# Kernel tuning notes

Hardware: AMD Instinct MI355X
Metric: run time of the kernel (lower is better)

## Reference

```python
"""One layer of a hybrid diffusion / flow-matching backbone (parallel head groups:
bidirectional chunked GLA + short gated convolution, macaron SwiGLU pair, adaLN
modulation, context as an un-noised prefix of the same trunk), run for two
groups of requests sharing the same weights.

Inputs:
  x_prompt  (BATCH, SEQ, D_MODEL)          context tokens of new requests
  x_sample  (DEC_BATCH, DEC_SEQ, D_MODEL)  noisy latent tokens (grid, GRID_W columns)
  state_gla (DEC_BATCH, DEPTH, 2, GLA_HEADS, GLA_DK, GLA_DV)
            cached final context GLA states per layer, [forward, backward]
  c         (DEC_BATCH, D_MODEL)           conditioning vectors of the latent requests
  weights (see setup_inputs)
Output tuple (y_prompt, y_sample, new_state_gla):
  y_prompt      (BATCH, SEQ, D_MODEL)
  y_sample      (DEC_BATCH, DEC_SEQ, D_MODEL)
  new_state_gla (BATCH, DEPTH, 2, GLA_HEADS, GLA_DK, GLA_DV)
"""
import jax, jax.numpy as jnp
from jax import lax
import numpy as np

D_MODEL = 1024
BATCH = 32
SEQ = 256
DEPTH = 1
DEC_BATCH = 4
DEC_SEQ = 2048

GRID_W = 64
GLA_WIDTH = 512
GLA_HEADS = 4
GLA_DK = 64
GLA_DV = 128
QK_W = GLA_HEADS * GLA_DK
GLA_LOWRANK = 16
GLA_TAU = 16.0
GLA_CHUNK = 64
CONV_WIDTH = 512
CONV_K = 3
MIX_WIDTH = GLA_WIDTH + CONV_WIDTH
D_FF = 2816
N_MOD = 9
EPS = 1e-6
SPLITS = [QK_W, QK_W, GLA_WIDTH, GLA_WIDTH, GLA_LOWRANK, GLA_LOWRANK, CONV_WIDTH, CONV_WIDTH, CONV_WIDTH]
IN_COLS = sum(SPLITS)
SPLIT_IDX = list(np.cumsum(SPLITS)[:-1])


def rmsnorm(x, g):
    xf = x.astype(jnp.float32)
    y = xf * lax.rsqrt(jnp.mean(xf * xf, axis=-1, keepdims=True) + EPS)
    return (y * g.astype(jnp.float32)).astype(x.dtype)


def ada_mod(cvec, w, b):
    return (jax.nn.silu(cvec) @ w + b).reshape(cvec.shape[0], N_MOD, D_MODEL)


def swiglu(h, w1, w3, w2):
    return (jax.nn.silu(h @ w1) * (h @ w3)) @ w2


def conv3_centred(u, w):
    up = jnp.pad(u, [(0, 0)] * (u.ndim - 2) + [(1, 1), (0, 0)])
    return w[0] * up[..., :-2, :] + w[1] * up[..., 1:-1, :] + w[2] * up[..., 2:, :]


def gla_chunked(q, k, v, log_a, s0):
    b, h, l, _ = q.shape
    dv = v.shape[-1]
    n = l // GLA_CHUNK

    def to_chunks(t):
        return jnp.moveaxis(t.reshape(b, h, n, GLA_CHUNK, t.shape[-1]), 2, 0)

    mask = jnp.tril(jnp.ones((GLA_CHUNK, GLA_CHUNK), bool))[:, :, None]

    def step(s, inp):
        qc, kc, vc, ac = inp
        cum = jnp.cumsum(ac, axis=2)
        o_inter = jnp.einsum('bhtd,bhde->bhte', qc * jnp.exp(cum), s)
        diff = cum[:, :, :, None, :] - cum[:, :, None, :, :]
        decay = jnp.where(mask, jnp.exp(jnp.where(mask, diff, 0.0)), 0.0)
        scores = jnp.einsum('bhtd,bhsd,bhtsd->bhts', qc, kc, decay)
        o_intra = jnp.einsum('bhts,bhse->bhte', scores, vc)
        total = cum[:, :, -1:, :]
        s_new = jnp.exp(total[:, :, 0, :])[..., None] * s + jnp.einsum(
            'bhsd,bhse->bhde', kc * jnp.exp(total - cum), vc)
        return s_new, o_inter + o_intra

    s_fin, o = lax.scan(step, s0, (to_chunks(q), to_chunks(k), to_chunks(v), to_chunks(log_a)))
    return jnp.moveaxis(o, 0, 2).reshape(b, h, l, dv), s_fin


def heads(t, dh):
    b, l, _ = t.shape
    return jnp.transpose(t.reshape(b, l, GLA_HEADS, dh), (0, 2, 1, 3)).astype(jnp.float32)


def mixer(h, w_in, w_decay, b_decay, gla_norm, conv_w, w_out, s0_f, s0_b, rows):
    b, l, _ = h.shape
    proj = h @ w_in
    q, k, v, g, lr_f, lr_b, cb, cc, ch = jnp.split(proj, SPLIT_IDX, axis=-1)
    qh = heads(q, GLA_DK) * (GLA_DK ** -0.5)
    kh = heads(k, GLA_DK)
    vh = heads(v, GLA_DV)
    la_f = heads(jax.nn.log_sigmoid((lr_f @ w_decay[0] + b_decay[0]).astype(jnp.float32)) / GLA_TAU, GLA_DK)
    la_b = heads(jax.nn.log_sigmoid((lr_b @ w_decay[1] + b_decay[1]).astype(jnp.float32)) / GLA_TAU, GLA_DK)
    o_f, s_f = gla_chunked(qh, kh, vh, la_f, s0_f.astype(jnp.float32))
    fl = lambda t: jnp.flip(t, axis=2)
    o_b, s_b = gla_chunked(fl(qh), fl(kh), fl(vh), fl(la_b), s0_b.astype(jnp.float32))
    o = o_f + fl(o_b)
    o = o * lax.rsqrt(jnp.mean(o * o, axis=-1, keepdims=True) + EPS)
    o = jnp.transpose(o, (0, 2, 1, 3)).reshape(b, l, GLA_WIDTH) * gla_norm.astype(jnp.float32)
    o_gla = (o * jax.nn.silu(g.astype(jnp.float32))).astype(h.dtype)
    u = cc * ch
    if rows is None:
        cu = conv3_centred(u, conv_w)
    else:
        cu = conv3_centred(u.reshape(b, rows, GRID_W, CONV_WIDTH), conv_w).reshape(b, l, CONV_WIDTH)
    o_conv = cb * cu
    return jnp.concatenate([o_gla, o_conv], axis=-1) @ w_out, s_f, s_b


def block(x, mods, s0_f, s0_b, rows, norm_ffn1, w1_ffn1, w3_ffn1, w2_ffn1, norm_mix, w_in,
          w_decay, b_decay, gla_norm, conv_w, w_out, norm_ffn2, w1_ffn2, w3_ffn2, w2_ffn2):
    m = lambda i: mods[:, i, None, :]
    h = rmsnorm(x, norm_ffn1) * (1.0 + m(1)) + m(0)
    x = x + 0.5 * m(2) * swiglu(h, w1_ffn1, w3_ffn1, w2_ffn1)
    h = rmsnorm(x, norm_mix) * (1.0 + m(4)) + m(3)
    mix, s_f, s_b = mixer(h, w_in, w_decay, b_decay, gla_norm, conv_w, w_out, s0_f, s0_b, rows)
    x = x + m(5) * mix
    h = rmsnorm(x, norm_ffn2) * (1.0 + m(7)) + m(6)
    x = x + 0.5 * m(8) * swiglu(h, w1_ffn2, w3_ffn2, w2_ffn2)
    return x, s_f, s_b


def setup_inputs(seed: int = 0) -> dict:
    key = jax.random.key(seed)
    ks = jax.random.split(key, 32)
    nrm = lambda i, shape, s: jax.random.normal(ks[i], shape, jnp.float32) * s
    gain = lambda i, shape: 1.0 + 0.05 * jax.random.normal(ks[i], shape, jnp.float32)
    return {
        "x_prompt": nrm(0, (BATCH, SEQ, D_MODEL), 1.0),
        "x_sample": nrm(1, (DEC_BATCH, DEC_SEQ, D_MODEL), 1.0),
        "state_gla": nrm(2, (DEC_BATCH, DEPTH, 2, GLA_HEADS, GLA_DK, GLA_DV), 0.5),
        "c": nrm(3, (DEC_BATCH, D_MODEL), 1.0),
        "c_ctx": nrm(4, (D_MODEL,), 1.0),
        "w_ada": nrm(5, (DEPTH, D_MODEL, N_MOD * D_MODEL), D_MODEL ** -0.5),
        "b_ada": nrm(6, (DEPTH, N_MOD * D_MODEL), 0.02),
        "norm_ffn1": gain(7, (DEPTH, D_MODEL)),
        "w1_ffn1": nrm(8, (DEPTH, D_MODEL, D_FF), D_MODEL ** -0.5),
        "w3_ffn1": nrm(9, (DEPTH, D_MODEL, D_FF), D_MODEL ** -0.5),
        "w2_ffn1": nrm(10, (DEPTH, D_FF, D_MODEL), D_FF ** -0.5),
        "norm_mix": gain(11, (DEPTH, D_MODEL)),
        "w_in": nrm(12, (DEPTH, D_MODEL, IN_COLS), D_MODEL ** -0.5),
        "w_decay": nrm(13, (DEPTH, 2, GLA_LOWRANK, QK_W), GLA_LOWRANK ** -0.5),
        "b_decay": nrm(14, (DEPTH, 2, QK_W), 0.1),
        "gla_norm": gain(15, (DEPTH, GLA_WIDTH)),
        "conv_w": nrm(16, (DEPTH, CONV_K, CONV_WIDTH), CONV_K ** -0.5),
        "w_out": nrm(17, (DEPTH, MIX_WIDTH, D_MODEL), MIX_WIDTH ** -0.5),
        "norm_ffn2": gain(18, (DEPTH, D_MODEL)),
        "w1_ffn2": nrm(19, (DEPTH, D_MODEL, D_FF), D_MODEL ** -0.5),
        "w3_ffn2": nrm(20, (DEPTH, D_MODEL, D_FF), D_MODEL ** -0.5),
        "w2_ffn2": nrm(21, (DEPTH, D_FF, D_MODEL), D_FF ** -0.5),
        "final_norm": gain(22, (D_MODEL,)),
    }


def reference(x_prompt, x_sample, state_gla, c, c_ctx, w_ada, b_ada, norm_ffn1, w1_ffn1, w3_ffn1,
              w2_ffn1, norm_mix, w_in, w_decay, b_decay, gla_norm, conv_w, w_out, norm_ffn2,
              w1_ffn2, w3_ffn2, w2_ffn2, final_norm):
    rows = x_sample.shape[1] // GRID_W
    xp, xs = x_prompt, x_sample
    new_states = []
    for l in range(DEPTH):
        lw = (norm_ffn1[l], w1_ffn1[l], w3_ffn1[l], w2_ffn1[l], norm_mix[l], w_in[l], w_decay[l],
              b_decay[l], gla_norm[l], conv_w[l], w_out[l], norm_ffn2[l], w1_ffn2[l], w3_ffn2[l], w2_ffn2[l])
        mod_ctx = ada_mod(c_ctx[None, :], w_ada[l], b_ada[l])
        zeros = jnp.zeros((xp.shape[0], GLA_HEADS, GLA_DK, GLA_DV), jnp.float32)
        xp, s_f, s_b = block(xp, mod_ctx, zeros, zeros, None, *lw)
        new_states.append(jnp.stack([s_f, s_b], axis=1))
        mod_lat = ada_mod(c, w_ada[l], b_ada[l])
        xs, _, _ = block(xs, mod_lat, state_gla[:, l, 0], state_gla[:, l, 1], rows, *lw)
    y_prompt = rmsnorm(xp, final_norm)
    y_sample = rmsnorm(xs, final_norm)
    new_state_gla = jnp.stack(new_states, axis=1)
    return (y_prompt, y_sample, new_state_gla)
```

## Files before the change

kernel.hip:

```cpp
#include <hip/hip_runtime.h>
#include <hip/hip_cooperative_groups.h>
#include <cstdio>
#include <cstdint>
namespace cg = cooperative_groups;
namespace pg8 {
#define PG8_LAS __attribute__((address_space(3)))
typedef unsigned short bf16_t;
typedef short bf16x8 __attribute__((ext_vector_type(8)));
typedef float f32x4 __attribute__((ext_vector_type(4)));
typedef unsigned u32x4 __attribute__((ext_vector_type(4)));
constexpr int BM = 256, BK = 64, HALF = 128, HTB = HALF * BK * 2  , STAGE_BYTES = 8 * HTB, NXCD = 8, WGM = 8;

__host__ __device__ __forceinline__ int lds_byte(int r, int c) { const int st = (r >> 4) * 2 + (c >> 5), rr = r & 15, cc = c & 31, ob = rr * 64 + cc * 2; return st * 1024 + (ob ^ (((ob >> 9) & 1) << 5)); }
__host__ __device__ __forceinline__ void stage_rc(int b, int& R, int& C) { const int st = b / 1024, sb = b % 1024, swz = sb ^ (((sb >> 9) & 1) << 5); R = (st >> 1) * 16 + swz / 64; C = (st & 1) * 32 + (swz % 64) / 2; }
__host__ __device__ __forceinline__ int perm32(int rho) { const int n = rho >> 4, i = rho & 15; return 8 * (i >> 2) + 4 * n + (i & 3); }

struct Unit { int pm, pn; };
struct Gemm { const bf16_t* A; const bf16_t* Bt; int M, N, K; };

struct StaticOrder {
    int nM, nN, nwg, G, c;
    __host__ __device__ void init(int M, int N, int G_, int c_) { nM = M / BM; nN = N / BM; nwg = nM * nN; G = G_; c = c_; }
    __host__ __device__ bool next(int i, Unit& u) const {
        const long L = (long)i * G + c; if (L >= nwg) return false;
// ... 334 lines not shown
#pragma unroll
        for (int j = 0; j < 4; ++j) { v[j] = xr[64 * j]; s += (v[j].x * v[j].x + v[j].y * v[j].y) + (v[j].z * v[j].z + v[j].w * v[j].w); }
        const float rstd = rsqrtf(wave_sum(s) * (1.f / DM) + EPS);
        unsigned long long* o8 = (unsigned long long*)(H + (size_t)m * DM) + lane;
#pragma unroll
        for (int j = 0; j < 4; ++j) {
            const f32x4 g = gp[64 * j], a = sc[64 * j], b = sh[64 * j];
            const f32x4 y = (v[j] * rstd * g) * (a + 1.f) + b;
            o8[64 * j] = (unsigned long long)pk2(y.x, y.y) | ((unsigned long long)pk2(y.z, y.w) << 32);
        }
    }
}
__device__ __forceinline__ void phase_final_norm(float* X, const float* gain, int gw, int NGW, int lane) {
    for (int m = gw; m < NTOK; m += NGW) {
        f32x4* xr = (f32x4*)(X + (size_t)m * DM) + lane;
        const f32x4* gp = (const f32x4*)gain + lane;
        f32x4 v[4]; float s = 0.f;
#pragma unroll
        for (int j = 0; j < 4; ++j) { v[j] = xr[64 * j]; s += (v[j].x * v[j].x + v[j].y * v[j].y) + (v[j].z * v[j].z + v[j].w * v[j].w); }
        const float rstd = rsqrtf(wave_sum(s) * (1.f / DM) + EPS);
#pragma unroll
        for (int j = 0; j < 4; ++j) xr[64 * j] = v[j] * rstd * gp[64 * j];
    }
}

constexpr int G_LR = 0, G_WD = 8192, G_BD = 16384, G_PT = 16896, G_CUM = 18944;
constexpr int G_QK = 51712;
constexpr int G_VT = 88576;
constexpr int G_SC = 107008;
constexpr int G_SSQ = 116224;
constexpr int G_ST = 0;
constexpr int RS = 72;

__device__ __forceinline__ void gla_cum(LAS unsigned char* L, const bf16* PROJ, const float* w_decay, const float* b_decay, int row0, int h, int tid) {
    LAS float* LR = (LAS float*)(L + G_LR); LAS float* WD = (LAS float*)(L + G_WD); LAS float* BD = (LAS float*)(L + G_BD);
    LAS float* PT = (LAS float*)(L + G_PT); LAS float* CUM = (LAS float*)(L + G_CUM);
    { const int t = tid >> 3, part = tid & 7;
      const v2u raw = *(const v2u*)(PROJ + (size_t)(row0 + t) * NINP + PC_LR + 4 * part);
      LAS float* dst = LR + ((part >> 2) * 64 + t) * 16 + (part & 3) * 4;
      dst[0] = bflo(raw.x); dst[1] = bfhi(raw.x); dst[2] = bflo(raw.y); dst[3] = bfhi(raw.y); }
    { const int idx = tid * 4, dir = idx >> 10, j = (idx >> 6) & 15, d = idx & 63;
      *(LAS f32x4*)(WD + idx) = *(const f32x4*)(w_decay + dir * 4096 + j * 256 + h * 64 + d); }
    if (tid < 128) BD[tid] = b_decay[(tid >> 6) * 256 + h * 64 + (tid & 63)];
    __syncthreads();
    const int d = tid & 63, dir = (tid >> 6) & 1, part = tid >> 7;
    {
        float wreg[16];
#pragma unroll
        for (int j = 0; j < 16; ++j) wreg[j] = WD[dir * 1024 + j * 64 + d];
        const float bias = BD[dir * 64 + d];
        float run = 0.f;
#pragma unroll
        for (int i = 0; i < 16; ++i) {
            const int t = dir == 0 ? part * 16 + i : part * 16 + 15 - i;
            const LAS float* lr = LR + (dir * 64 + t) * 16;
            float x = bias;
#pragma unroll
            for (int j = 0; j < 16; ++j) x += lr[j] * wreg[j];
            const float la = (fminf(x, 0.f) - log1pf(expf(-fabsf(x)))) * (1.f / 16.f);
            run += la; CUM[(dir * 64 + t) * 64 + d] = run;
        }
        PT[(dir * 4 + part) * 64 + d] = run;
    }
    __syncthreads();
    {
        float off = 0.f;
#pragma unroll
        for (int p = 0; p < 4; ++p) { const float v = PT[(dir * 4 + p) * 64 + d]; if (dir == 0 ? p < part : p > part) off += v; }
#pragma unroll
        for (int i = 0; i < 16; ++i) CUM[(dir * 64 + part * 16 + i) * 64 + d] += off;
    }
    __syncthreads();
}
__device__ __forceinline__ void gla_load_vt(LAS unsigned char* L, const bf16* PROJ, int row0, int h, int tid) {
    LAS bf16* VT = (LAS bf16*)(L + G_VT);
    const int s = tid >> 3, e0 = (tid & 7) * 16;
    const v4u* src = (const v4u*)(PROJ + (size_t)(row0 + s) * NINP + PC_V + h * 128 + e0);
    const v4u a = src[0], b = src[1];
    const unsigned w[8] = {a.x, a.y, a.z, a.w, b.x, b.y, b.z, b.w};
#pragma unroll
    for (int i = 0; i < 8; ++i) { VT[(e0 + 2 * i) * RS + s] = (bf16)(w[i] & 0xffffu); VT[(e0 + 2 * i + 1) * RS + s] = (bf16)(w[i] >> 16); }
}
#define MFMA16(a, b, c) __builtin_amdgcn_mfma_f32_16x16x32_bf16((a), (b), (c), 0, 0, 0)
#define LDFRAG(base, row, kk) (*(const LAS bf16x8*)((base) + (row) * RS + (kk) * 32 + fq * 8))

__device__ __forceinline__ void phase_gla_local(LAS unsigned char* L, const bf16* PROJ, const float* w_decay, const float* b_decay, float* STATE, float* TOT, int tid) {
    const int wave = tid >> 6, lane = tid & 63, fr = lane & 15, fq = lane >> 4;
    LAS float* CUM = (LAS float*)(L + G_CUM); LAS bf16* KT = (LAS bf16*)(L + G_QK); LAS bf16* VT = (LAS bf16*)(L + G_VT);
    for (int unit = blockIdx.x; unit < 1024; unit += gridDim.x) {
        const int gc = unit >> 2, h = unit & 3, row0 = gc * 64;
        gla_cum(L, PROJ, w_decay, b_decay, row0, h, tid);
        { const int s = tid >> 3, d0 = (tid & 7) * 8;
          const v4u kr = *(const v4u*)(PROJ + (size_t)(row0 + s) * NINP + PC_K + h * 64 + d0);
          const unsigned w[4] = {kr.x, kr.y, kr.z, kr.w};
#pragma unroll
          for (int i = 0; i < 8; ++i) {
              const int d = d0 + i; const float k = (i & 1) ? bfhi(w[i >> 1]) : bflo(w[i >> 1]);
              const float tf = CUM[(63) * 64 + d], tb = CUM[(64 + 0) * 64 + d];
              const float cf = CUM[s * 64 + d], cb = CUM[(64 + s) * 64 + d];
              const unsigned pf = pk2(k * expf(tf - cf), 0.f), pb = pk2(k * expf(tb - cb), 0.f);
              KT[(d) * RS + s] = (bf16)(pf & 0xffffu); KT[(64 + d) * RS + s] = (bf16)(pb & 0xffffu);
          } }
        gla_load_vt(L, PROJ, row0, h, tid);
        if (tid < 128) { const int dir = tid >> 6, d = tid & 63; TOT[(size_t)((gc * 4 + h) * 2 + dir) * 64 + d] = dir == 0 ? CUM[63 * 64 + d] : CUM[64 * 64 + d]; }
        __syncthreads();
        { const int dir = wave >> 2, dt = wave & 3;
          const bf16x8 q0 = LDFRAG(KT, dir * 64 + dt * 16 + fr, 0), q1 = LDFRAG(KT, dir * 64 + dt * 16 + fr, 1);
          float* dst = STATE + (size_t)((gc * 4 + h) * 2 + dir) * 8192 + (dt * 16 + fr) * 128 + 4 * fq;
#pragma unroll
          for (int i = 0; i < 8; ++i) {
              const bf16x8 p0 = LDFRAG(VT, i * 16 + fr, 0), p1 = LDFRAG(VT, i * 16 + fr, 1);
              f32x4 acc = {0.f, 0.f, 0.f, 0.f};
              acc = MFMA16(p0, q0, acc); acc = MFMA16(p1, q1, acc);
              *(f32x4*)(dst + i * 16) = acc;
          } }
        __syncthreads();
    }
}

__device__ __forceinline__ void scan_chain(int item, bool sample, float* STATE, const float* TOT, const float* state_in, float* new_state) {
    const int e4 = item & 31, d = (item >> 5) & 63, dir = (item >> 11) & 1, h = (item >> 12) & 3, seq = item >> 14;
    const int N = sample ? 32 : 4, gc0 = sample ? 128 + 32 * seq : 4 * seq;
    f32x4 S = {0.f, 0.f, 0.f, 0.f};
    const size_t sidx = (size_t)((seq * 2 + dir) * 4 + h) * 8192 + d * 128 + e4 * 4;
    if (sample) S = *(const f32x4*)(state_in + sidx);
    for (int st = 0; st < N; st += 4) {
        f32x4 loc[4]; float a[4]; float* p[4];
#pragma unroll
        for (int i = 0; i < 4; ++i) {
            const int c = dir == 0 ? st + i : N - 1 - (st + i); const size_t g = (size_t)((gc0 + c) * 4 + h) * 2 + dir;
            p[i] = STATE + g * 8192 + d * 128 + e4 * 4; loc[i] = *(const f32x4*)p[i]; a[i] = TOT[g * 64 + d];
        }
#pragma unroll
        for (int i = 0; i < 4; ++i) { *(f32x4*)p[i] = S; S = S * expf(a[i]) + loc[i]; }
    }
    if (!sample) *(f32x4*)(new_state + sidx) = S;
}
__device__ __forceinline__ void phase_scan(float* STATE, const float* TOT, const float* state_in, float* new_state, int gtid, int nthr) {
    for (int v = gtid; v < 131072; v += nthr) {
        if (v < 65536) { scan_chain(v, true, STATE, TOT, state_in, new_state); scan_chain(v, false, STATE, TOT, state_in, new_state); }
        else { for (int i = 0; i < 7; ++i) scan_chain(65536 + i * 65536 + (v - 65536), false, STATE, TOT, state_in, new_state); }
    }
}

__device__ __forceinline__ void phase_gla_out(LAS unsigned char* L, const bf16* PROJ, const float* w_decay, const float* b_decay, const float* STATE,
                                              const float* gla_norm, const float* conv_w, bf16* MIX, int tid) {
    const int wave = tid >> 6, lane = tid & 63, fr = lane & 15, fq = lane >> 4;
    LAS float* CUM = (LAS float*)(L + G_CUM);
    LAS bf16* QF = (LAS bf16*)(L + G_QK); LAS bf16* KF = QF + 64 * RS; LAS bf16* QB = KF + 64 * RS; LAS bf16* KB = QB + 64 * RS;
    LAS bf16* VT = (LAS bf16*)(L + G_VT); LAS bf16* SC = (LAS bf16*)(L + G_SC); LAS float* SSQ = (LAS float*)(L + G_SSQ);
    LAS bf16* STF = (LAS bf16*)(L + G_ST); LAS bf16* STB = STF + 128 * RS;
    for (int unit = blockIdx.x; unit < 1024; unit += gridDim.x) {
        const int gc = unit >> 2, h = unit & 3, row0 = gc * 64;
        { const int t = tid >> 3, c0 = 128 * h + (tid & 7) * 16;
          const bool sample = gc >= 128; const int tl = sample ? t : (gc & 3) * 64 + t, Lseg = sample ? 64 : 256;
          const bool hasp = tl > 0, hasn = tl < Lseg - 1;
          const bf16* prow = PROJ + (size_t)(row0 + t) * NINP;
#pragma unroll
          for (int half = 0; half < 2; ++half) {
              const int c = c0 + half * 8;
              const v4u cbv = *(const v4u*)(prow + PC_CB + c);
              const v4u ccm = *(const v4u*)(prow + PC_CC + c), chm = *(const v4u*)(prow + PC_CH + c);
              v4u ccp = {0u, 0u, 0u, 0u}, chp = ccp, ccn = ccp, chn = ccp;
              if (hasp) { ccp = *(const v4u*)(prow - NINP + PC_CC + c); chp = *(const v4u*)(prow - NINP + PC_CH + c); }
              if (hasn) { ccn = *(const v4u*)(prow + NINP + PC_CC + c); chn = *(const v4u*)(prow + NINP + PC_CH + c); }
              const unsigned cbw[4] = {cbv.x, cbv.y, cbv.z, cbv.w}, ccmw[4] = {ccm.x, ccm.y, ccm.z, ccm.w}, chmw[4] = {chm.x, chm.y, chm.z, chm.w};
              const unsigned ccpw[4] = {ccp.x, ccp.y, ccp.z, ccp.w}, chpw[4] = {chp.x, chp.y, chp.z, chp.w}, ccnw[4] = {ccn.x, ccn.y, ccn.z, ccn.w}, chnw[4] = {chn.x, chn.y, chn.z, chn.w};
              unsigned ow[4];
#pragma unroll
              for (int i = 0; i < 4; ++i) {
                  const float w0a = conv_w[c + 2 * i], w1a = conv_w[512 + c + 2 * i], w2a = conv_w[1024 + c + 2 * i];
                  const float w0b = conv_w[c + 2 * i + 1], w1b = conv_w[512 + c + 2 * i + 1], w2b = conv_w[1024 + c + 2 * i + 1];
                  const float lo = bflo(cbw[i]) * (w0a * bflo(ccpw[i]) * bflo(chpw[i]) + w1a * bflo(ccmw[i]) * bflo(chmw[i]) + w2a * bflo(ccnw[i]) * bflo(chnw[i]));
                  const float hi = bfhi(cbw[i]) * (w0b * bfhi(ccpw[i]) * bfhi(chpw[i]) + w1b * bfhi(ccmw[i]) * bfhi(chmw[i]) + w2b * bfhi(ccnw[i]) * bfhi(chnw[i]));
                  ow[i] = pk2(lo, hi);
              }
              *(v4u*)(MIX + (size_t)(row0 + t) * DM + 512 + c) = (v4u){ow[0], ow[1], ow[2], ow[3]};
          } }
        gla_cum(L, PROJ, w_decay, b_decay, row0, h, tid);
        { const int s = tid >> 3, d0 = (tid & 7) * 8;
          const v4u qr = *(const v4u*)(PROJ + (size_t)(row0 + s) * NINP + PC_Q + h * 64 + d0);
          const v4u kr = *(const v4u*)(PROJ + (size_t)(row0 + s) * NINP + PC_K + h * 64 + d0);
          const unsigned qw[4] = {qr.x, qr.y, qr.z, qr.w}, kw[4] = {kr.x, kr.y, kr.z, kr.w};
          unsigned oqf[4], okf[4], oqb[4], okb[4];
#pragma unroll
          for (int i = 0; i < 4; ++i) {
              const int d = d0 + 2 * i;
              const float cf0 = CUM[s * 64 + d], cf1 = CUM[s * 64 + d + 1], cb0 = CUM[(64 + s) * 64 + d], cb1 = CUM[(64 + s) * 64 + d + 1];
              const float q0 = bflo(qw[i]) * 0.125f, q1 = bfhi(qw[i]) * 0.125f, k0 = bflo(kw[i]), k1 = bfhi(kw[i]);
              oqf[i] = pk2(q0 * expf(cf0), q1 * expf(cf1)); okf[i] = pk2(k0 * expf(-cf0), k1 * expf(-cf1));
              oqb[i] = pk2(q0 * expf(cb0), q1 * expf(cb1)); okb[i] = pk2(k0 * expf(-cb0), k1 * expf(-cb1));
          }
          *(LAS v4u*)(QF + s * RS + d0) = (v4u){oqf[0], oqf[1], oqf[2], oqf[3]}; *(LAS v4u*)(KF + s * RS + d0) = (v4u){okf[0], okf[1], okf[2], okf[3]};
          *(LAS v4u*)(QB + s * RS + d0) = (v4u){oqb[0], oqb[1], oqb[2], oqb[3]}; *(LAS v4u*)(KB + s * RS + d0) = (v4u){okb[0], okb[1], okb[2], okb[3]}; }
        gla_load_vt(L, PROJ, row0, h, tid);
        __syncthreads();
#pragma unroll
        for (int dir = 0; dir < 2; ++dir) {
            const float* sp = STATE + (size_t)((gc * 4 + h) * 2 + dir) * 8192;
            LAS bf16* ST = dir == 0 ? STF : STB;
#pragma unroll
            for (int i = 0; i < 2; ++i) {
                const int idx = tid + 512 * i, d2 = idx >> 5, e4 = idx & 31;
                const f32x4 s0 = *(const f32x4*)(sp + (2 * d2) * 128 + e4 * 4), s1 = *(const f32x4*)(sp + (2 * d2 + 1) * 128 + e4 * 4);
#pragma unroll
                for (int r = 0; r < 4; ++r) *(LAS unsigned*)(ST + (e4 * 4 + r) * RS + 2 * d2) = pk2(s0[r], s1[r]);
            }
        }
        { const int tt = wave & 3;
          const bf16x8 qf0 = LDFRAG(QF, tt * 16 + fr, 0), qf1 = LDFRAG(QF, tt * 16 + fr, 1), qb0 = LDFRAG(QB, tt * 16 + fr, 0), qb1 = LDFRAG(QB, tt * 16 + fr, 1);
#pragma unroll
          for (int j = 0; j < 2; ++j) {
              const int st = (wave >> 2) * 2 + j;
              const bf16x8 kf0 = LDFRAG(KF, st * 16 + fr, 0), kf1 = LDFRAG(KF, st * 16 + fr, 1), kb0 = LDFRAG(KB, st * 16 + fr, 0), kb1 = LDFRAG(KB, st * 16 + fr, 1);
              f32x4 af = {0.f, 0.f, 0.f, 0.f}, ab = {0.f, 0.f, 0.f, 0.f};
              af = MFMA16(kf0, qf0, af); af = MFMA16(kf1, qf1, af);
              ab = MFMA16(kb0, qb0, ab); ab = MFMA16(kb1, qb1, ab);
              const int t = tt * 16 + fr, s0 = st * 16 + 4 * fq;
              float v[4];
#pragma unroll
              for (int r = 0; r < 4; ++r) { const int s = s0 + r; v[r] = (s <= t ? af[r] : 0.f) + (s >= t ? ab[r] : 0.f); }
              *(LAS v2u*)(SC + t * RS + s0) = (v2u){pk2(v[0], v[1]), pk2(v[2], v[3])};
          } }
        __syncthreads();
        const int tt = wave & 3, eh = wave >> 2, t = tt * 16 + fr;
        f32x4 o[4]; float ssq = 0.f;
        { const bf16x8 a0 = LDFRAG(SC, t, 0), a1 = LDFRAG(SC, t, 1), b0 = LDFRAG(QF, t, 0), b1 = LDFRAG(QF, t, 1), c0 = LDFRAG(QB, t, 0), c1 = LDFRAG(QB, t, 1);
#pragma unroll
          for (int i4 = 0; i4 < 4; ++i4) {
              const int er = (eh * 4 + i4) * 16 + fr;
              f32x4 acc = {0.f, 0.f, 0.f, 0.f};
              acc = MFMA16(LDFRAG(VT, er, 0), a0, acc); acc = MFMA16(LDFRAG(VT, er, 1), a1, acc);
              acc = MFMA16(LDFRAG(STF, er, 0), b0, acc); acc = MFMA16(LDFRAG(STF, er, 1), b1, acc);
              acc = MFMA16(LDFRAG(STB, er, 0), c0, acc); acc = MFMA16(LDFRAG(STB, er, 1), c1, acc);
              o[i4] = acc; ssq += (acc[0] * acc[0] + acc[1] * acc[1]) + (acc[2] * acc[2] + acc[3] * acc[3]);
          } }
        ssq += __shfl_xor(ssq, 16); ssq += __shfl_xor(ssq, 32);
        if (fq == 0) SSQ[eh * 64 + t] = ssq;
        __syncthreads();
        { const float rstd = rsqrtf((SSQ[t] + SSQ[64 + t]) * (1.f / 128.f) + EPS);
          const bf16* grow = PROJ + (size_t)(row0 + t) * NINP + PC_G + h * 128;
          bf16* orow = MIX + (size_t)(row0 + t) * DM + h * 128;
#pragma unroll
          for (int i4 = 0; i4 < 4; ++i4) {
              const int e = (eh * 4 + i4) * 16 + 4 * fq;
              const v2u gr = *(const v2u*)(grow + e); const f32x4 gn = *(const f32x4*)(gla_norm + h * 128 + e);
              const float y0 = o[i4][0] * rstd * gn[0] * silu_f(bflo(gr.x)), y1 = o[i4][1] * rstd * gn[1] * silu_f(bfhi(gr.x));
              const float y2 = o[i4][2] * rstd * gn[2] * silu_f(bflo(gr.y)), y3 = o[i4][3] * rstd * gn[3] * silu_f(bfhi(gr.y));
              *(v2u*)(orow + e) = (v2u){pk2(y0, y1), pk2(y2, y3)};
          } }
        __syncthreads();
    }
}

#define XB_TMO      128
#define XB_XCNT(j)  (256  + 64 * (j))
#define XB_XSUB(j)  (1280 + 64 * (j))
#define XB_XGEN(j)  (2304 + 64 * (j))
#define XB_TOP      3328
#define XB_TOPGEN   3392
#define XCD_BAR_WORDS 3456
#define XB_SPIN_CAP (1u << 18)

__device__ __forceinline__ unsigned xb_ld(unsigned* p)              { return __hip_atomic_load(p, __ATOMIC_RELAXED, __HIP_MEMORY_SCOPE_AGENT); }
__device__ __forceinline__ unsigned xb_add(unsigned* p, unsigned v) { return __hip_atomic_fetch_add(p, v, __ATOMIC_RELAXED, __HIP_MEMORY_SCOPE_AGENT); }
__device__ __forceinline__ unsigned xb_xcc_id() { return (unsigned)__builtin_amdgcn_s_getreg((3 << 11) | 20) & 0xFu; }
#define XB_SPIN(cond, bar) do { unsigned _sp = 0; while (cond) { __builtin_amdgcn_s_sleep(1); \
    if ((++_sp & 255u) == 0u) { if (xb_ld(&(bar)[XB_TMO])) break; if (_sp > XB_SPIN_CAP) { atomicAdd(&(bar)[XB_TMO], 1u); break; } } } } while (0)

struct XcdBarrier {
    unsigned* bar; unsigned x;
    volatile LAS unsigned* st;
};

__device__ __forceinline__ XcdBarrier xcd_barrier_post(unsigned* bar, volatile LAS unsigned* st) {
    XcdBarrier b; b.bar = bar; b.x = xb_xcc_id(); b.st = st;
    if (threadIdx.x == 0) (void)xb_add(&bar[XB_XCNT(b.x)], 1u);
    return b;
}
__device__ __forceinline__ void xcd_barrier_complete(unsigned* bar, unsigned x, unsigned& nloc, unsigned& nx) {
    const unsigned G = gridDim.x * gridDim.y * gridDim.z;
// ... 77 lines not shown
#define GW (blockIdx.x * 8 + wave)
#define NGW_ (gridDim.x * 8)
#define GTID (blockIdx.x * 512 + tid)
#define NTHR (gridDim.x * 512)
#define P_MODS ((float*)(WSP() + WS_MODS))
#define P_H ((bf16*)(WSP() + WS_H))
#define P_PROJ ((bf16*)(WSP() + WS_PROJ))
#define P_STATE ((float*)(WSP() + WS_STATE))
#define P_TOT ((float*)(WSP() + WS_TOT))

    for (int r_ = 0; r_ < REP_P0; ++r_) {
    phase_mods(L, ARGF(I_C), ARGF(I_CCTX), ARGF(I_WADA), ARGF(I_BADA), P_MODS, tid);
    { WPtrs W{ARGF(I_W1A), ARGF(I_W3A), ARGF(I_W2A), ARGF(I_WIN), ARGF(I_WOUT), ARGF(I_W1B), ARGF(I_W3B), ARGF(I_W2B)};
      phase_weights(L, W, WSP(), GW, NGW_, wave, lane, GTID, NTHR); }
    __syncthreads(); }
    GSYNC();
    for (int r_ = 0; r_ < REP_NORM; ++r_) phase_normmod(ARGF(I_XP), ARGF(I_XS), ARGF(I_NF1), P_MODS, 0, 1, P_H, GW, NGW_, lane);
    GSYNC();
    { unsigned char* ws = WSP(); pg8::Gemm g{(const bf16*)(ws + WS_H), (const bf16*)(ws + WS_WUP1), NTOK, 2 * DFF, DM}; pg8::StaticOrder S; S.init(NTOK, 2 * DFF, gridDim.x, (int)blockIdx.x);
      EpiSwiglu E{(bf16*)(ws + WS_PROJ), DFF}; pg8::gemm_phase<EpiSwiglu, pg8::StaticOrder, true, true>(L, g, S, E); }
    GSYNC();
    { unsigned char* ws = WSP(); pg8::Gemm g{(const bf16*)(ws + WS_PROJ), (const bf16*)(ws + WS_WDN1), NTOK, DM, DFF}; pg8::StaticOrder S; S.init(NTOK, DM, gridDim.x, (int)blockIdx.x);
      EpiResid E{ARGF(I_XP), ARGF(I_XS), OUTP(), (const float*)(ws + WS_MODS), 2, 0.5f}; pg8::gemm_phase<EpiResid, pg8::StaticOrder, true, true>(L, g, S, E); }
    GSYNC();
    { float* RES = OUTP(); phase_normmod(RES, RES + (size_t)NP * DM, ARGF(I_NMIX), P_MODS, 3, 4, P_H, GW, NGW_, lane); }
    GSYNC();
    { unsigned char* ws = WSP(); pg8::Gemm g{(const bf16*)(ws + WS_H), (const bf16*)(ws + WS_WIN), NTOK, NINP, DM}; pg8::StaticOrder S; S.init(NTOK, NINP, gridDim.x, (int)blockIdx.x);
      pg8::EpiBf16<0> E{(bf16*)(ws + WS_PROJ), NINP, nullptr, 0, 0, 1.f}; pg8::gemm_phase<pg8::EpiBf16<0>, pg8::StaticOrder, true, true>(L, g, S, E); }
    GSYNC();
    for (int r_ = 0; r_ < REP_GLA; ++r_) phase_gla_local(L, P_PROJ, ARGF(I_WDEC), ARGF(I_BDEC), P_STATE, P_TOT, tid);
    GSYNC();
    phase_scan(P_STATE, P_TOT, ARGF(I_STATE), OUTP() + (size_t)NTOK * DM, GTID, NTHR);
    GSYNC();
    for (int r_ = 0; r_ < REP_GLA; ++r_) phase_gla_out(L, P_PROJ, ARGF(I_WDEC), ARGF(I_BDEC), P_STATE, ARGF(I_GNORM), ARGF(I_CONVW), P_H, tid);
    GSYNC();
    { unsigned char* ws = WSP(); float* RES = OUTP(); pg8::Gemm g{(const bf16*)(ws + WS_H), (const bf16*)(ws + WS_WOUT), NTOK, DM, DM}; pg8::StaticOrder S; S.init(NTOK, DM, gridDim.x, (int)blockIdx.x);
      EpiResid E{RES, RES + (size_t)NP * DM, RES, (const float*)(ws + WS_MODS), 5, 1.0f}; pg8::gemm_phase<EpiResid, pg8::StaticOrder, true, true>(L, g, S, E); }
    GSYNC();
    { float* RES = OUTP(); phase_normmod(RES, RES + (size_t)NP * DM, ARGF(I_NF2), P_MODS, 6, 7, P_H, GW, NGW_, lane); }
    GSYNC();
    { unsigned char* ws = WSP(); pg8::Gemm g{(const bf16*)(ws + WS_H), (const bf16*)(ws + WS_WUP2), NTOK, 2 * DFF, DM}; pg8::StaticOrder S; S.init(NTOK, 2 * DFF, gridDim.x, (int)blockIdx.x);
      EpiSwiglu E{(bf16*)(ws + WS_PROJ), DFF}; pg8::gemm_phase<EpiSwiglu, pg8::StaticOrder, true, true>(L, g, S, E); }
    GSYNC();
    { unsigned char* ws = WSP(); float* RES = OUTP(); pg8::Gemm g{(const bf16*)(ws + WS_PROJ), (const bf16*)(ws + WS_WDN2), NTOK, DM, DFF}; pg8::StaticOrder S; S.init(NTOK, DM, gridDim.x, (int)blockIdx.x);
      EpiResid E{RES, RES + (size_t)NP * DM, RES, (const float*)(ws + WS_MODS), 8, 0.5f}; pg8::gemm_phase<EpiResid, pg8::StaticOrder, true, true>(L, g, S, E); }
    GSYNC();
    phase_final_norm(OUTP(), ARGF(I_FNORM), GW, NGW_, lane);
}

extern "C" void kernel_launch(void* const* d_in, const int* in_sizes, int n_in, void* d_out, int out_size, void* d_ws, size_t ws_size, hipStream_t stream) {
    static int grid = 0;
    if (grid == 0) {
        if (n_in != 23 || ws_size < WS_END) { fprintf(stderr, "kernel_launch: unexpected n_in %d / ws %zu\n", n_in, ws_size); grid = -1; return; }
        int dev = 0, cus = 0, per_cu = 0;
        hipGetDevice(&dev);
        hipDeviceGetAttribute(&cus, hipDeviceAttributeMultiprocessorCount, dev);
        if (hipFuncSetAttribute((const void*)mega_fwd, hipFuncAttributeMaxDynamicSharedMemorySize, LDS_BYTES) != hipSuccess) { fprintf(stderr, "kernel_launch: hipFuncSetAttribute failed\n"); grid = -1; return; }
        hipOccupancyMaxActiveBlocksPerMultiprocessor(&per_cu, (const void*)mega_fwd, 512, LDS_BYTES);
        if (per_cu < 1) per_cu = 1;
        (void)hipGetLastError();
        grid = cus;
        if (grid > 256) grid = 256;
    }
    if (grid < 0) return;
    Args a{};
    const float** p = (const float**)&a;
    for (int i = 0; i < 23; ++i) p[i] = (const float*)d_in[i];
// ... 7 lines not shown
```

Before: 1.108 ms.

## Prefetch GLA chunk inputs before cumulative decay and split conv into own pass

The GLA local and output phases now issue all global loads up front: low-rank, decay weights, K/Q/V, state tiles and gate. These loads are held in registers until the cumulative-decay LDS computation finishes, so memory latency overlaps with compute. The short convolution moves out of the per-unit GLA loop into a separate grid-strided pass with vectorised weight loads. Precise expf and log1pf are replaced with the fast __expf and __logf intrinsics, and the low-rank dot product reads LDS as float4. The prefetched state and gate values raise register pressure, and the fast intrinsics slightly change numerics.

New measurement: 1.055 ms. 1.05x faster.

```diff
diff --git a/kernel.hip b/kernel.hip
--- a/kernel.hip
+++ b/kernel.hip
@@ -390,16 +390,22 @@
 constexpr int G_ST = 0;
 constexpr int RS = 72;
 
-__device__ __forceinline__ void gla_cum(LAS unsigned char* L, const bf16* PROJ, const float* w_decay, const float* b_decay, int row0, int h, int tid) {
+struct CumIn { v2u lr; f32x4 wd; float bd; };
+__device__ __forceinline__ CumIn gla_cum_load(const bf16* PROJ, const float* w_decay, const float* b_decay, int row0, int h, int tid) {
+    CumIn ci;
+    { const int t = tid >> 3, part = tid & 7; ci.lr = *(const v2u*)(PROJ + (size_t)(row0 + t) * NINP + PC_LR + 4 * part); }
+    { const int idx = tid * 4, dir = idx >> 10, j = (idx >> 6) & 15, d = idx & 63; ci.wd = *(const f32x4*)(w_decay + dir * 4096 + j * 256 + h * 64 + d); }
+    ci.bd = b_decay[((tid >> 6) & 1) * 256 + h * 64 + (tid & 63)];
+    return ci;
+}
+__device__ __forceinline__ void gla_cum_compute(LAS unsigned char* L, const CumIn& ci, int tid) {
     LAS float* LR = (LAS float*)(L + G_LR); LAS float* WD = (LAS float*)(L + G_WD); LAS float* BD = (LAS float*)(L + G_BD);
     LAS float* PT = (LAS float*)(L + G_PT); LAS float* CUM = (LAS float*)(L + G_CUM);
     { const int t = tid >> 3, part = tid & 7;
-      const v2u raw = *(const v2u*)(PROJ + (size_t)(row0 + t) * NINP + PC_LR + 4 * part);
       LAS float* dst = LR + ((part >> 2) * 64 + t) * 16 + (part & 3) * 4;
-      dst[0] = bflo(raw.x); dst[1] = bfhi(raw.x); dst[2] = bflo(raw.y); dst[3] = bfhi(raw.y); }
-    { const int idx = tid * 4, dir = idx >> 10, j = (idx >> 6) & 15, d = idx & 63;
-      *(LAS f32x4*)(WD + idx) = *(const f32x4*)(w_decay + dir * 4096 + j * 256 + h * 64 + d); }
-    if (tid < 128) BD[tid] = b_decay[(tid >> 6) * 256 + h * 64 + (tid & 63)];
+      *(LAS f32x4*)dst = (f32x4){bflo(ci.lr.x), bfhi(ci.lr.x), bflo(ci.lr.y), bfhi(ci.lr.y)}; }
+    *(LAS f32x4*)(WD + tid * 4) = ci.wd;
+    if (tid < 128) BD[tid] = ci.bd;
     __syncthreads();
     const int d = tid & 63, dir = (tid >> 6) & 1, part = tid >> 7;
     {
@@ -411,11 +417,11 @@
 #pragma unroll
         for (int i = 0; i < 16; ++i) {
             const int t = dir == 0 ? part * 16 + i : part * 16 + 15 - i;
-            const LAS float* lr = LR + (dir * 64 + t) * 16;
+            const LAS f32x4* lr = (const LAS f32x4*)(LR + (dir * 64 + t) * 16);
             float x = bias;
 #pragma unroll
-            for (int j = 0; j < 16; ++j) x += lr[j] * wreg[j];
-            const float la = (fminf(x, 0.f) - log1pf(expf(-fabsf(x)))) * (1.f / 16.f);
+            for (int j = 0; j < 4; ++j) { const f32x4 v = lr[j]; x += v[0] * wreg[4 * j] + v[1] * wreg[4 * j + 1] + v[2] * wreg[4 * j + 2] + v[3] * wreg[4 * j + 3]; }
+            const float la = (fminf(x, 0.f) - __logf(1.f + __expf(-fabsf(x)))) * (1.f / 16.f);
             run += la; CUM[(dir * 64 + t) * 64 + d] = run;
         }
         PT[(dir * 4 + part) * 64 + d] = run;
@@ -430,12 +436,16 @@
     }
     __syncthreads();
 }
-__device__ __forceinline__ void gla_load_vt(LAS unsigned char* L, const bf16* PROJ, int row0, int h, int tid) {
+struct VIn { v4u a, b; };
+__device__ __forceinline__ VIn gla_v_load(const bf16* PROJ, int row0, int h, int tid) {
+    const int s = tid >> 3, e0 = (tid & 7) * 16;
+    const v4u* src = (const v4u*)(PROJ + (size_t)(row0 + s) * NINP + PC_V + h * 128 + e0);
+    VIn v; v.a = src[0]; v.b = src[1]; return v;
+}
+__device__ __forceinline__ void gla_v_store(LAS unsigned char* L, const VIn& v, int tid) {
     LAS bf16* VT = (LAS bf16*)(L + G_VT);
     const int s = tid >> 3, e0 = (tid & 7) * 16;
-    const v4u* src = (const v4u*)(PROJ + (size_t)(row0 + s) * NINP + PC_V + h * 128 + e0);
-    const v4u a = src[0], b = src[1];
-    const unsigned w[8] = {a.x, a.y, a.z, a.w, b.x, b.y, b.z, b.w};
+    const unsigned w[8] = {v.a.x, v.a.y, v.a.z, v.a.w, v.b.x, v.b.y, v.b.z, v.b.w};
 #pragma unroll
     for (int i = 0; i < 8; ++i) { VT[(e0 + 2 * i) * RS + s] = (bf16)(w[i] & 0xffffu); VT[(e0 + 2 * i + 1) * RS + s] = (bf16)(w[i] >> 16); }
 }
@@ -447,19 +457,21 @@
     LAS float* CUM = (LAS float*)(L + G_CUM); LAS bf16* KT = (LAS bf16*)(L + G_QK); LAS bf16* VT = (LAS bf16*)(L + G_VT);
     for (int unit = blockIdx.x; unit < 1024; unit += gridDim.x) {
         const int gc = unit >> 2, h = unit & 3, row0 = gc * 64;
-        gla_cum(L, PROJ, w_decay, b_decay, row0, h, tid);
-        { const int s = tid >> 3, d0 = (tid & 7) * 8;
-          const v4u kr = *(const v4u*)(PROJ + (size_t)(row0 + s) * NINP + PC_K + h * 64 + d0);
-          const unsigned w[4] = {kr.x, kr.y, kr.z, kr.w};
+        const CumIn ci = gla_cum_load(PROJ, w_decay, b_decay, row0, h, tid);
+        const int s = tid >> 3, d0 = (tid & 7) * 8;
+        const v4u kr = *(const v4u*)(PROJ + (size_t)(row0 + s) * NINP + PC_K + h * 64 + d0);
+        const VIn vin = gla_v_load(PROJ, row0, h, tid);
+        gla_cum_compute(L, ci, tid);
+        { const unsigned w[4] = {kr.x, kr.y, kr.z, kr.w};
 #pragma unroll
           for (int i = 0; i < 8; ++i) {
               const int d = d0 + i; const float k = (i & 1) ? bfhi(w[i >> 1]) : bflo(w[i >> 1]);
               const float tf = CUM[(63) * 64 + d], tb = CUM[(64 + 0) * 64 + d];
               const float cf = CUM[s * 64 + d], cb = CUM[(64 + s) * 64 + d];
-              const unsigned pf = pk2(k * expf(tf - cf), 0.f), pb = pk2(k * expf(tb - cb), 0.f);
+              const unsigned pf = pk2(k * __expf(tf - cf), 0.f), pb = pk2(k * __expf(tb - cb), 0.f);
               KT[(d) * RS + s] = (bf16)(pf & 0xffffu); KT[(64 + d) * RS + s] = (bf16)(pb & 0xffffu);
           } }
-        gla_load_vt(L, PROJ, row0, h, tid);
+        gla_v_store(L, vin, tid);
         if (tid < 128) { const int dir = tid >> 6, d = tid & 63; TOT[(size_t)((gc * 4 + h) * 2 + dir) * 64 + d] = dir == 0 ? CUM[63 * 64 + d] : CUM[64 * 64 + d]; }
         __syncthreads();
         { const int dir = wave >> 2, dt = wave & 3;
@@ -501,8 +513,38 @@
     }
 }
 
+__device__ __forceinline__ void phase_conv(const bf16* PROJ, const float* conv_w, bf16* MIX, int gtid, int nthr) {
+#pragma unroll 2
+    for (int item = gtid; item < NTOK * 64; item += nthr) {
+        const int row = item >> 6, c = (item & 63) * 8;
+        const bool sample = row >= NP; const int tl = sample ? (row & 63) : (row & 255), Lseg = sample ? 64 : 256;
+        const bool hasp = tl > 0, hasn = tl < Lseg - 1;
+        const bf16* prow = PROJ + (size_t)row * NINP;
+        const v4u cbv = *(const v4u*)(prow + PC_CB + c);
+        const v4u ccm = *(const v4u*)(prow + PC_CC + c), chm = *(const v4u*)(prow + PC_CH + c);
+        v4u ccp = {0u, 0u, 0u, 0u}, chp = ccp, ccn = ccp, chn = ccp;
+        if (hasp) { ccp = *(const v4u*)(prow - NINP + PC_CC + c); chp = *(const v4u*)(prow - NINP + PC_CH + c); }
+        if (hasn) { ccn = *(const v4u*)(prow + NINP + PC_CC + c); chn = *(const v4u*)(prow + NINP + PC_CH + c); }
+        const f32x4 w0l = *(const f32x4*)(conv_w + c), w0h = *(const f32x4*)(conv_w + c + 4);
+        const f32x4 w1l = *(const f32x4*)(conv_w + 512 + c), w1h = *(const f32x4*)(conv_w + 512 + c + 4);
+        const f32x4 w2l = *(const f32x4*)(conv_w + 1024 + c), w2h = *(const f32x4*)(conv_w + 1024 + c + 4);
+        const float w0[8] = {w0l[0], w0l[1], w0l[2], w0l[3], w0h[0], w0h[1], w0h[2], w0h[3]};
+        const float w1[8] = {w1l[0], w1l[1], w1l[2], w1l[3], w1h[0], w1h[1], w1h[2], w1h[3]};
+        const float w2[8] = {w2l[0], w2l[1], w2l[2], w2l[3], w2h[0], w2h[1], w2h[2], w2h[3]};
+        const unsigned cbw[4] = {cbv.x, cbv.y, cbv.z, cbv.w}, ccmw[4] = {ccm.x, ccm.y, ccm.z, ccm.w}, chmw[4] = {chm.x, chm.y, chm.z, chm.w};
+        const unsigned ccpw[4] = {ccp.x, ccp.y, ccp.z, ccp.w}, chpw[4] = {chp.x, chp.y, chp.z, chp.w}, ccnw[4] = {ccn.x, ccn.y, ccn.z, ccn.w}, chnw[4] = {chn.x, chn.y, chn.z, chn.w};
+        unsigned ow[4];
+#pragma unroll
+        for (int i = 0; i < 4; ++i) {
+            const float lo = bflo(cbw[i]) * (w0[2 * i] * bflo(ccpw[i]) * bflo(chpw[i]) + w1[2 * i] * bflo(ccmw[i]) * bflo(chmw[i]) + w2[2 * i] * bflo(ccnw[i]) * bflo(chnw[i]));
+            const float hi = bfhi(cbw[i]) * (w0[2 * i + 1] * bfhi(ccpw[i]) * bfhi(chpw[i]) + w1[2 * i + 1] * bfhi(ccmw[i]) * bfhi(chmw[i]) + w2[2 * i + 1] * bfhi(ccnw[i]) * bfhi(chnw[i]));
+            ow[i] = pk2(lo, hi);
+        }
+        *(v4u*)(MIX + (size_t)row * DM + 512 + c) = (v4u){ow[0], ow[1], ow[2], ow[3]};
+    }
+}
 __device__ __forceinline__ void phase_gla_out(LAS unsigned char* L, const bf16* PROJ, const float* w_decay, const float* b_decay, const float* STATE,
-                                              const float* gla_norm, const float* conv_w, bf16* MIX, int tid) {
+                                              const float* gla_norm, bf16* MIX, int tid) {
     const int wave = tid >> 6, lane = tid & 63, fr = lane & 15, fq = lane >> 4;
     LAS float* CUM = (LAS float*)(L + G_CUM);
     LAS bf16* QF = (LAS bf16*)(L + G_QK); LAS bf16* KF = QF + 64 * RS; LAS bf16* QB = KF + 64 * RS; LAS bf16* KB = QB + 64 * RS;
@@ -510,63 +552,50 @@
     LAS bf16* STF = (LAS bf16*)(L + G_ST); LAS bf16* STB = STF + 128 * RS;
     for (int unit = blockIdx.x; unit < 1024; unit += gridDim.x) {
         const int gc = unit >> 2, h = unit & 3, row0 = gc * 64;
-        { const int t = tid >> 3, c0 = 128 * h + (tid & 7) * 16;
-          const bool sample = gc >= 128; const int tl = sample ? t : (gc & 3) * 64 + t, Lseg = sample ? 64 : 256;
-          const bool hasp = tl > 0, hasn = tl < Lseg - 1;
-          const bf16* prow = PROJ + (size_t)(row0 + t) * NINP;
-#pragma unroll
-          for (int half = 0; half < 2; ++half) {
-              const int c = c0 + half * 8;
-              const v4u cbv = *(const v4u*)(prow + PC_CB + c);
-              const v4u ccm = *(const v4u*)(prow + PC_CC + c), chm = *(const v4u*)(prow + PC_CH + c);
-              v4u ccp = {0u, 0u, 0u, 0u}, chp = ccp, ccn = ccp, chn = ccp;
-              if (hasp) { ccp = *(const v4u*)(prow - NINP + PC_CC + c); chp = *(const v4u*)(prow - NINP + PC_CH + c); }
-              if (hasn) { ccn = *(const v4u*)(prow + NINP + PC_CC + c); chn = *(const v4u*)(prow + NINP + PC_CH + c); }
-              const unsigned cbw[4] = {cbv.x, cbv.y, cbv.z, cbv.w}, ccmw[4] = {ccm.x, ccm.y, ccm.z, ccm.w}, chmw[4] = {chm.x, chm.y, chm.z, chm.w};
-              const unsigned ccpw[4] = {ccp.x, ccp.y, ccp.z, ccp.w}, chpw[4] = {chp.x, chp.y, chp.z, chp.w}, ccnw[4] = {ccn.x, ccn.y, ccn.z, ccn.w}, chnw[4] = {chn.x, chn.y, chn.z, chn.w};
-              unsigned ow[4];
-#pragma unroll
-              for (int i = 0; i < 4; ++i) {
-                  const float w0a = conv_w[c + 2 * i], w1a = conv_w[512 + c + 2 * i], w2a = conv_w[1024 + c + 2 * i];
-                  const float w0b = conv_w[c + 2 * i + 1], w1b = conv_w[512 + c + 2 * i + 1], w2b = conv_w[1024 + c + 2 * i + 1];
-                  const float lo = bflo(cbw[i]) * (w0a * bflo(ccpw[i]) * bflo(chpw[i]) + w1a * bflo(ccmw[i]) * bflo(chmw[i]) + w2a * bflo(ccnw[i]) * bflo(chnw[i]));
-                  const float hi = bfhi(cbw[i]) * (w0b * bfhi(ccpw[i]) * bfhi(chpw[i]) + w1b * bfhi(ccmw[i]) * bfhi(chmw[i]) + w2b * bfhi(ccnw[i]) * bfhi(chnw[i]));
-                  ow[i] = pk2(lo, hi);
-              }
-              *(v4u*)(MIX + (size_t)(row0 + t) * DM + 512 + c) = (v4u){ow[0], ow[1], ow[2], ow[3]};
-          } }
-        gla_cum(L, PROJ, w_decay, b_decay, row0, h, tid);
-        { const int s = tid >> 3, d0 = (tid & 7) * 8;
-          const v4u qr = *(const v4u*)(PROJ + (size_t)(row0 + s) * NINP + PC_Q + h * 64 + d0);
-          const v4u kr = *(const v4u*)(PROJ + (size_t)(row0 + s) * NINP + PC_K + h * 64 + d0);
-          const unsigned qw[4] = {qr.x, qr.y, qr.z, qr.w}, kw[4] = {kr.x, kr.y, kr.z, kr.w};
+        const int tt = wave & 3, eh = wave >> 2, t = tt * 16 + fr;
+        const CumIn ci = gla_cum_load(PROJ, w_decay, b_decay, row0, h, tid);
+        const int s = tid >> 3, d0 = (tid & 7) * 8;
+        const v4u qr = *(const v4u*)(PROJ + (size_t)(row0 + s) * NINP + PC_Q + h * 64 + d0);
+        const v4u kr = *(const v4u*)(PROJ + (size_t)(row0 + s) * NINP + PC_K + h * 64 + d0);
+        const VIn vin = gla_v_load(PROJ, row0, h, tid);
+        f32x4 st0[2][2], st1[2][2];
+#pragma unroll
+        for (int dir = 0; dir < 2; ++dir) {
+            const float* sp = STATE + (size_t)((gc * 4 + h) * 2 + dir) * 8192;
+#pragma unroll
+            for (int i = 0; i < 2; ++i) { const int idx = tid + 512 * i, d2 = idx >> 5, e4 = idx & 31;
+                st0[dir][i] = *(const f32x4*)(sp + (2 * d2) * 128 + e4 * 4); st1[dir][i] = *(const f32x4*)(sp + (2 * d2 + 1) * 128 + e4 * 4); }
+        }
+        v2u gr[4];
+        { const bf16* grow = PROJ + (size_t)(row0 + t) * NINP + PC_G + h * 128;
+#pragma unroll
+          for (int i4 = 0; i4 < 4; ++i4) gr[i4] = *(const v2u*)(grow + (eh * 4 + i4) * 16 + 4 * fq); }
+        gla_cum_compute(L, ci, tid);
+        { const unsigned qw[4] = {qr.x, qr.y, qr.z, qr.w}, kw[4] = {kr.x, kr.y, kr.z, kr.w};
           unsigned oqf[4], okf[4], oqb[4], okb[4];
 #pragma unroll
           for (int i = 0; i < 4; ++i) {
               const int d = d0 + 2 * i;
               const float cf0 = CUM[s * 64 + d], cf1 = CUM[s * 64 + d + 1], cb0 = CUM[(64 + s) * 64 + d], cb1 = CUM[(64 + s) * 64 + d + 1];
               const float q0 = bflo(qw[i]) * 0.125f, q1 = bfhi(qw[i]) * 0.125f, k0 = bflo(kw[i]), k1 = bfhi(kw[i]);
-              oqf[i] = pk2(q0 * expf(cf0), q1 * expf(cf1)); okf[i] = pk2(k0 * expf(-cf0), k1 * expf(-cf1));
-              oqb[i] = pk2(q0 * expf(cb0), q1 * expf(cb1)); okb[i] = pk2(k0 * expf(-cb0), k1 * expf(-cb1));
+              oqf[i] = pk2(q0 * __expf(cf0), q1 * __expf(cf1)); okf[i] = pk2(k0 * __expf(-cf0), k1 * __expf(-cf1));
+              oqb[i] = pk2(q0 * __expf(cb0), q1 * __expf(cb1)); okb[i] = pk2(k0 * __expf(-cb0), k1 * __expf(-cb1));
           }
           *(LAS v4u*)(QF + s * RS + d0) = (v4u){oqf[0], oqf[1], oqf[2], oqf[3]}; *(LAS v4u*)(KF + s * RS + d0) = (v4u){okf[0], okf[1], okf[2], okf[3]};
           *(LAS v4u*)(QB + s * RS + d0) = (v4u){oqb[0], oqb[1], oqb[2], oqb[3]}; *(LAS v4u*)(KB + s * RS + d0) = (v4u){okb[0], okb[1], okb[2], okb[3]}; }
-        gla_load_vt(L, PROJ, row0, h, tid);
+        gla_v_store(L, vin, tid);
         __syncthreads();
 #pragma unroll
         for (int dir = 0; dir < 2; ++dir) {
-            const float* sp = STATE + (size_t)((gc * 4 + h) * 2 + dir) * 8192;
             LAS bf16* ST = dir == 0 ? STF : STB;
 #pragma unroll
             for (int i = 0; i < 2; ++i) {
                 const int idx = tid + 512 * i, d2 = idx >> 5, e4 = idx & 31;
-                const f32x4 s0 = *(const f32x4*)(sp + (2 * d2) * 128 + e4 * 4), s1 = *(const f32x4*)(sp + (2 * d2 + 1) * 128 + e4 * 4);
-#pragma unroll
-                for (int r = 0; r < 4; ++r) *(LAS unsigned*)(ST + (e4 * 4 + r) * RS + 2 * d2) = pk2(s0[r], s1[r]);
+#pragma unroll
+                for (int r = 0; r < 4; ++r) *(LAS unsigned*)(ST + (e4 * 4 + r) * RS + 2 * d2) = pk2(st0[dir][i][r], st1[dir][i][r]);
             }
         }
-        { const int tt = wave & 3;
-          const bf16x8 qf0 = LDFRAG(QF, tt * 16 + fr, 0), qf1 = LDFRAG(QF, tt * 16 + fr, 1), qb0 = LDFRAG(QB, tt * 16 + fr, 0), qb1 = LDFRAG(QB, tt * 16 + fr, 1);
+        { const bf16x8 qf0 = LDFRAG(QF, tt * 16 + fr, 0), qf1 = LDFRAG(QF, tt * 16 + fr, 1), qb0 = LDFRAG(QB, tt * 16 + fr, 0), qb1 = LDFRAG(QB, tt * 16 + fr, 1);
 #pragma unroll
           for (int j = 0; j < 2; ++j) {
               const int st = (wave >> 2) * 2 + j;
@@ -574,14 +603,13 @@
               f32x4 af = {0.f, 0.f, 0.f, 0.f}, ab = {0.f, 0.f, 0.f, 0.f};
               af = MFMA16(kf0, qf0, af); af = MFMA16(kf1, qf1, af);
               ab = MFMA16(kb0, qb0, ab); ab = MFMA16(kb1, qb1, ab);
-              const int t = tt * 16 + fr, s0 = st * 16 + 4 * fq;
+              const int s0 = st * 16 + 4 * fq;
               float v[4];
 #pragma unroll
-              for (int r = 0; r < 4; ++r) { const int s = s0 + r; v[r] = (s <= t ? af[r] : 0.f) + (s >= t ? ab[r] : 0.f); }
+              for (int r = 0; r < 4; ++r) { const int sx = s0 + r; v[r] = (sx <= t ? af[r] : 0.f) + (sx >= t ? ab[r] : 0.f); }
               *(LAS v2u*)(SC + t * RS + s0) = (v2u){pk2(v[0], v[1]), pk2(v[2], v[3])};
           } }
         __syncthreads();
-        const int tt = wave & 3, eh = wave >> 2, t = tt * 16 + fr;
         f32x4 o[4]; float ssq = 0.f;
         { const bf16x8 a0 = LDFRAG(SC, t, 0), a1 = LDFRAG(SC, t, 1), b0 = LDFRAG(QF, t, 0), b1 = LDFRAG(QF, t, 1), c0 = LDFRAG(QB, t, 0), c1 = LDFRAG(QB, t, 1);
 #pragma unroll
@@ -597,14 +625,13 @@
         if (fq == 0) SSQ[eh * 64 + t] = ssq;
         __syncthreads();
         { const float rstd = rsqrtf((SSQ[t] + SSQ[64 + t]) * (1.f / 128.f) + EPS);
-          const bf16* grow = PROJ + (size_t)(row0 + t) * NINP + PC_G + h * 128;
           bf16* orow = MIX + (size_t)(row0 + t) * DM + h * 128;
 #pragma unroll
           for (int i4 = 0; i4 < 4; ++i4) {
               const int e = (eh * 4 + i4) * 16 + 4 * fq;
-              const v2u gr = *(const v2u*)(grow + e); const f32x4 gn = *(const f32x4*)(gla_norm + h * 128 + e);
-              const float y0 = o[i4][0] * rstd * gn[0] * silu_f(bflo(gr.x)), y1 = o[i4][1] * rstd * gn[1] * silu_f(bfhi(gr.x));
-              const float y2 = o[i4][2] * rstd * gn[2] * silu_f(bflo(gr.y)), y3 = o[i4][3] * rstd * gn[3] * silu_f(bfhi(gr.y));
+              const f32x4 gn = *(const f32x4*)(gla_norm + h * 128 + e);
+              const float y0 = o[i4][0] * rstd * gn[0] * silu_f(bflo(gr[i4].x)), y1 = o[i4][1] * rstd * gn[1] * silu_f(bfhi(gr[i4].x));
+              const float y2 = o[i4][2] * rstd * gn[2] * silu_f(bflo(gr[i4].y)), y3 = o[i4][3] * rstd * gn[3] * silu_f(bfhi(gr[i4].y));
               *(v2u*)(orow + e) = (v2u){pk2(y0, y1), pk2(y2, y3)};
           } }
         __syncthreads();
@@ -748,7 +775,7 @@
     GSYNC();
     phase_scan(P_STATE, P_TOT, ARGF(I_STATE), OUTP() + (size_t)NTOK * DM, GTID, NTHR);
     GSYNC();
-    for (int r_ = 0; r_ < REP_GLA; ++r_) phase_gla_out(L, P_PROJ, ARGF(I_WDEC), ARGF(I_BDEC), P_STATE, ARGF(I_GNORM), ARGF(I_CONVW), P_H, tid);
+    for (int r_ = 0; r_ < REP_GLA; ++r_) { phase_conv(P_PROJ, ARGF(I_CONVW), P_H, GTID, NTHR); phase_gla_out(L, P_PROJ, ARGF(I_WDEC), ARGF(I_BDEC), P_STATE, ARGF(I_GNORM), P_H, tid); }
     GSYNC();
     { unsigned char* ws = WSP(); float* RES = OUTP(); pg8::Gemm g{(const bf16*)(ws + WS_H), (const bf16*)(ws + WS_WOUT), NTOK, DM, DM}; pg8::StaticOrder S; S.init(NTOK, DM, gridDim.x, (int)blockIdx.x);
       EpiResid E{RES, RES + (size_t)NP * DM, RES, (const float*)(ws + WS_MODS), 5, 1.0f}; pg8::gemm_phase<EpiResid, pg8::StaticOrder, true, true>(L, g, S, E); }
```
